# Kernel tuning notes

Measured on AMD Instinct MI355X. Metric: run time of the kernel, lower is better.

Reference implementation:

```python
import math
import jax
import jax.numpy as jnp
from jax import lax
import numpy as np

D_MODEL = 2048
BATCH = 4
SEQ = 2048
DEPTH = 1

MIX_WIDTH = D_MODEL
GDN_HEADS = 8
GDN_HEAD_DIM = 128
GDN_WIDTH = GDN_HEADS * GDN_HEAD_DIM
GDN_CONV = 4
GDN_CHUNK = 64
MOBA_HEADS = 8
MOBA_HEAD_DIM = (MIX_WIDTH - GDN_WIDTH) // MOBA_HEADS
MOBA_WIDTH = MOBA_HEADS * MOBA_HEAD_DIM
MOBA_BLOCK = 256
MOBA_TOPK = 3
MOBA_Q_CHUNK = 32
ROPE_DIM = MOBA_HEAD_DIM // 4
ROPE_THETA = 500000.0
D_FF = 256 * ((8 * D_MODEL // 3 + 255) // 256)
N_MOD = 9
NORM_EPS = 1e-6
IN_COLS = 4 * GDN_WIDTH + 2 * GDN_HEADS + 3 * MOBA_WIDTH


def rms_norm(x, g):
    xf = x.astype(jnp.float32)
    y = xf * lax.rsqrt(jnp.mean(xf * xf, axis=-1, keepdims=True) + NORM_EPS)
    return (y * g.astype(jnp.float32)).astype(x.dtype)


def l2_normalize(x):
    return x * lax.rsqrt(jnp.sum(x * x, axis=-1, keepdims=True) + NORM_EPS)


def swiglu(h, w_gate, w_up, w_down):
    return (jax.nn.silu(h @ w_gate) * (h @ w_up)) @ w_down


def causal_depthwise_conv(x, w):
    K = w.shape[0]
    S = x.shape[1]
    xp = jnp.pad(x, ((0, 0), (K - 1, 0), (0, 0)))
    y = xp[:, 0:S] * w[0]
    for j in range(1, K):
        y = y + xp[:, j:j + S] * w[j]
    return y


def partial_rope(x, pos):
    inv_freq = ROPE_THETA ** (-jnp.arange(0, ROPE_DIM, 2, dtype=jnp.float32) / ROPE_DIM)
    ang = pos.astype(jnp.float32)[:, None] * inv_freq[None, :]
    cos, sin = jnp.cos(ang), jnp.sin(ang)
    x_rot, x_pass = x[..., :ROPE_DIM], x[..., ROPE_DIM:]
    half = ROPE_DIM // 2
    x1 = x_rot[..., :half].astype(jnp.float32)
    x2 = x_rot[..., half:].astype(jnp.float32)
    rot = jnp.concatenate([x1 * cos - x2 * sin, x2 * cos + x1 * sin], axis=-1)
    return jnp.concatenate([rot.astype(x.dtype), x_pass], axis=-1)


def chunked_gated_delta_rule(q, k, v, g, beta):
    B, H, S, dk = q.shape
    dv = v.shape[-1]
    C = GDN_CHUNK
    S_pad = -(-S // C) * C
    pad = S_pad - S
    q, k, v = [jnp.pad(t, ((0, 0), (0, 0), (0, pad), (0, 0))) for t in (q, k, v)]
    g, beta = [jnp.pad(t, ((0, 0), (0, 0), (0, pad))) for t in (g, beta)]
    N = S_pad // C
    q = q * (dk ** -0.5)
    qc = q.reshape(B, H, N, C, dk)
    kc = k.reshape(B, H, N, C, dk)
    vc = v.reshape(B, H, N, C, dv)
    bc = beta.reshape(B, H, N, C)
    G = jnp.cumsum(g.reshape(B, H, N, C), axis=-1)
    tril = jnp.tril(jnp.ones((C, C), dtype=bool))
    strict = jnp.tril(jnp.ones((C, C), dtype=bool), -1)
    decay = jnp.exp(jnp.where(tril, G[..., :, None] - G[..., None, :], -jnp.inf))
    k_beta = kc * bc[..., None]
    v_beta = vc * bc[..., None]
    L = jnp.where(strict, jnp.einsum('bhnid,bhnjd->bhnij', k_beta, kc) * decay, 0.0)
    u = lax.linalg.triangular_solve(L, v_beta, left_side=True, lower=True, unit_diagonal=True)
    w = lax.linalg.triangular_solve(L, k_beta * jnp.exp(G)[..., None], left_side=True, lower=True,
                                    unit_diagonal=True)
    attn_intra = jnp.where(tril, jnp.einsum('bhnid,bhnjd->bhnij', qc, kc) * decay, 0.0)

    def step(state, inp):
        q_i, k_i, u_i, w_i, G_i, A_i = inp
        v_new = u_i - jnp.einsum('bhck,bhkv->bhcv', w_i, state)
        o_i = (jnp.einsum('bhck,bhkv->bhcv', q_i * jnp.exp(G_i)[..., None], state)
               + jnp.einsum('bhcj,bhjv->bhcv', A_i, v_new))
        g_last = G_i[..., -1]
        k_dec = k_i * jnp.exp(g_last[..., None] - G_i)[..., None]
        state = state * jnp.exp(g_last)[..., None, None] + jnp.einsum('bhck,bhcv->bhkv', k_dec, v_new)
        return state, o_i

    xs = tuple(jnp.moveaxis(t, 2, 0) for t in (qc, kc, u, w, G, attn_intra))
    state0 = jnp.zeros((B, H, dk, dv), jnp.float32)
    _, o = lax.scan(step, state0, xs)
    o = jnp.moveaxis(o, 0, 2).reshape(B, H, S_pad, dv)
    return o[:, :, :S]


def gated_deltanet(q, k, v, z, a, b, conv_w, a_log, dt_bias, norm_g):
    B, S, _ = q.shape
    dtype = q.dtype
    qkv = jax.nn.silu(causal_depthwise_conv(jnp.concatenate([q, k, v], axis=-1), conv_w))
    q, k, v = jnp.split(qkv.astype(jnp.float32), 3, axis=-1)
    to_heads = lambda t: t.reshape(B, S, GDN_HEADS, GDN_HEAD_DIM).transpose(0, 2, 1, 3)
    q = l2_normalize(to_heads(q))
    k = l2_normalize(to_heads(k))
    v = to_heads(v)
    beta = jax.nn.sigmoid(b.astype(jnp.float32)).transpose(0, 2, 1)
    g = (-jnp.exp(a_log.astype(jnp.float32))
         * jax.nn.softplus(a.astype(jnp.float32) + dt_bias.astype(jnp.float32))).transpose(0, 2, 1)
    o = chunked_gated_delta_rule(q, k, v, g, beta).transpose(0, 2, 1, 3)
    zf = z.astype(jnp.float32).reshape(B, S, GDN_HEADS, GDN_HEAD_DIM)
    o = rms_norm(o, norm_g) * jax.nn.silu(zf)
    return o.reshape(B, S, GDN_WIDTH).astype(dtype)


def moba_attention(q, k, v):
    B, H, S, hd = q.shape
    S_pad = -(-S // MOBA_BLOCK) * MOBA_BLOCK
    pad = S_pad - S
    q, k, v = [jnp.pad(t, ((0, 0), (0, 0), (0, pad), (0, 0))) for t in (q, k, v)]
    NB = S_pad // MOBA_BLOCK
    top = min(MOBA_TOPK, NB)
    kb = k.reshape(B, H, NB, MOBA_BLOCK, hd)
    vb = v.reshape(B, H, NB, MOBA_BLOCK, hd)
    kmean = jnp.mean(kb.astype(jnp.float32), axis=3)
    NQ = S_pad // MOBA_Q_CHUNK
    q_chunks = jnp.moveaxis(q.reshape(B, H, NQ, MOBA_Q_CHUNK, hd), 2, 0)
    bi = jnp.arange(B)[:, None, None, None]
    hi = jnp.arange(H)[None, :, None, None]
    scale = hd ** -0.5

    def one_chunk(args):
        q_i, ci = args
        qpos = ci * MOBA_Q_CHUNK + jnp.arange(MOBA_Q_CHUNK)
        own = (ci * MOBA_Q_CHUNK) // MOBA_BLOCK
        gate = jnp.einsum('bhqd,bhnd->bhqn', q_i.astype(jnp.float32), kmean)
        gate = jnp.where(jnp.arange(NB) < own, gate, -jnp.inf)
        _, sel = lax.top_k(gate, top)
        valid = jnp.arange(top) < own
        k_sel = kb[bi, hi, sel]
        v_sel = vb[bi, hi, sel]
        k_own = lax.dynamic_index_in_dim(kb, own, axis=2, keepdims=False)
        v_own = lax.dynamic_index_in_dim(vb, own, axis=2, keepdims=False)
        s_sel = jnp.einsum('bhqd,bhqtkd->bhqtk', q_i, k_sel).astype(jnp.float32) * scale
        s_sel = jnp.where(valid[:, None], s_sel, -jnp.inf)
        kpos = own * MOBA_BLOCK + jnp.arange(MOBA_BLOCK)
        s_own = jnp.einsum('bhqd,bhkd->bhqk', q_i, k_own).astype(jnp.float32) * scale
        s_own = jnp.where(kpos[None, :] <= qpos[:, None], s_own, -jnp.inf)
        s = jnp.concatenate([s_sel.reshape(B, H, MOBA_Q_CHUNK, top * MOBA_BLOCK), s_own], axis=-1)
        p = jax.nn.softmax(s, axis=-1).astype(v.dtype)
        p_sel = p[..., :top * MOBA_BLOCK].reshape(B, H, MOBA_Q_CHUNK, top, MOBA_BLOCK)
        p_own = p[..., top * MOBA_BLOCK:]
        return (jnp.einsum('bhqtk,bhqtkd->bhqd', p_sel, v_sel)
                + jnp.einsum('bhqk,bhkd->bhqd', p_own, v_own))

    out = lax.map(one_chunk, (q_chunks, jnp.arange(NQ)))
    out = jnp.moveaxis(out, 0, 2).reshape(B, H, S_pad, hd)
    return out[:, :, :S]


def hybrid_mixer(h, w_in, w_out, conv_w, a_log, dt_bias, norm_g, pos):
    B, S, _ = h.shape
    proj = h @ w_in
    sizes = [GDN_WIDTH] * 4 + [GDN_HEADS] * 2 + [MOBA_WIDTH] * 3
    cuts = [int(v) for v in np.cumsum(sizes)[:-1]]
    gq, gk, gv, gz, ga, gb, mq, mk, mv = jnp.split(proj, cuts, axis=-1)
    y_gdn = gated_deltanet(gq, gk, gv, gz, ga, gb, conv_w, a_log, dt_bias, norm_g)
    to_heads = lambda t: t.reshape(B, S, MOBA_HEADS, MOBA_HEAD_DIM).transpose(0, 2, 1, 3)
    mq = partial_rope(to_heads(mq), pos)
    mk = partial_rope(to_heads(mk), pos)
    y_moba = moba_attention(mq, mk, to_heads(mv)).transpose(0, 2, 1, 3).reshape(B, S, MOBA_WIDTH)
    return jnp.concatenate([y_gdn, y_moba.astype(y_gdn.dtype)], axis=-1) @ w_out


def setup_inputs(seed: int = 0) -> dict:
    key = jax.random.key(seed)
    ks = jax.random.split(key, 24)
    f32 = jnp.float32

    def dense(k, fan_in, shape, gain=1.0):
        return jax.random.normal(k, shape, f32) * (gain * fan_in ** -0.5)

    def gain_vec(k, n):
        return 1.0 + 0.1 * jax.random.normal(k, (DEPTH, n), f32)

    x = jax.random.normal(ks[0], (BATCH, SEQ, D_MODEL), f32)
    c = jax.random.normal(ks[1], (BATCH, D_MODEL), f32)
    w_ada = dense(ks[2], D_MODEL, (DEPTH, D_MODEL, N_MOD * D_MODEL), 0.5)
    b_ada = 0.02 * jax.random.normal(ks[3], (DEPTH, N_MOD * D_MODEL), f32)
    ffn1_pre_g = gain_vec(ks[4], D_MODEL)
    ffn1_post_g = gain_vec(ks[5], D_MODEL)
    ffn1_w_gate = dense(ks[6], D_MODEL, (DEPTH, D_MODEL, D_FF))
    ffn1_w_up = dense(ks[7], D_MODEL, (DEPTH, D_MODEL, D_FF))
    ffn1_w_down = dense(ks[8], D_FF, (DEPTH, D_FF, D_MODEL))
    mix_pre_g = gain_vec(ks[9], D_MODEL)
    mix_post_g = gain_vec(ks[10], D_MODEL)
    w_in = dense(ks[11], D_MODEL, (DEPTH, D_MODEL, IN_COLS))
    gdn_conv_w = dense(ks[12], GDN_CONV, (DEPTH, GDN_CONV, 3 * GDN_WIDTH))
    gdn_a_log = jnp.log(jax.random.uniform(ks[13], (DEPTH, GDN_HEADS), f32, 1.0, 16.0))
    dt = jnp.exp(jax.random.uniform(ks[14], (DEPTH, GDN_HEADS), f32, math.log(1e-3), math.log(1e-1)))
    gdn_dt_bias = dt + jnp.log(-jnp.expm1(-dt))
    gdn_norm_g = gain_vec(ks[15], GDN_HEAD_DIM)
    w_out = dense(ks[16], MIX_WIDTH, (DEPTH, MIX_WIDTH, D_MODEL))
    ffn2_pre_g = gain_vec(ks[17], D_MODEL)
    ffn2_post_g = gain_vec(ks[18], D_MODEL)
    ffn2_w_gate = dense(ks[19], D_MODEL, (DEPTH, D_MODEL, D_FF))
    ffn2_w_up = dense(ks[20], D_MODEL, (DEPTH, D_MODEL, D_FF))
    ffn2_w_down = dense(ks[21], D_FF, (DEPTH, D_FF, D_MODEL))
    return {"x": x, "c": c, "w_ada": w_ada, "b_ada": b_ada,
            "ffn1_pre_g": ffn1_pre_g, "ffn1_post_g": ffn1_post_g,
            "ffn1_w_gate": ffn1_w_gate, "ffn1_w_up": ffn1_w_up, "ffn1_w_down": ffn1_w_down,
            "mix_pre_g": mix_pre_g, "mix_post_g": mix_post_g, "w_in": w_in,
            "gdn_conv_w": gdn_conv_w, "gdn_a_log": gdn_a_log, "gdn_dt_bias": gdn_dt_bias,
            "gdn_norm_g": gdn_norm_g, "w_out": w_out,
            "ffn2_pre_g": ffn2_pre_g, "ffn2_post_g": ffn2_post_g,
            "ffn2_w_gate": ffn2_w_gate, "ffn2_w_up": ffn2_w_up, "ffn2_w_down": ffn2_w_down}


def reference(x, c, w_ada, b_ada, ffn1_pre_g, ffn1_post_g, ffn1_w_gate, ffn1_w_up, ffn1_w_down,
              mix_pre_g, mix_post_g, w_in, gdn_conv_w, gdn_a_log, gdn_dt_bias, gdn_norm_g, w_out,
              ffn2_pre_g, ffn2_post_g, ffn2_w_gate, ffn2_w_up, ffn2_w_down):
    B, S, _ = x.shape
    pos = jnp.arange(S)
    for l in range(DEPTH):
# ... rest of the reference not shown
```

## Files before the change

### kernel.hip

```cpp
#include <hip/hip_runtime.h>
#include <cstdio>
#include <cstdint>
#include <cmath>
namespace pg8 {
#define PG8_LAS __attribute__((address_space(3)))
typedef unsigned short bf16_t;
typedef short bf16x8 __attribute__((ext_vector_type(8)));
typedef float f32x4 __attribute__((ext_vector_type(4)));
typedef unsigned u32x4 __attribute__((ext_vector_type(4)));
constexpr int BM = 256, BK = 64, HALF = 128, HTB = HALF * BK * 2  , STAGE_BYTES = 8 * HTB, NXCD = 8, WGM = 8;

__host__ __device__ __forceinline__ int lds_byte(int r, int c) { const int st = (r >> 4) * 2 + (c >> 5), rr = r & 15, cc = c & 31, ob = rr * 64 + cc * 2; return st * 1024 + (ob ^ (((ob >> 9) & 1) << 5)); }
__host__ __device__ __forceinline__ void stage_rc(int b, int& R, int& C) { const int st = b / 1024, sb = b % 1024, swz = sb ^ (((sb >> 9) & 1) << 5); R = (st >> 1) * 16 + swz / 64; C = (st & 1) * 32 + (swz % 64) / 2; }
__host__ __device__ __forceinline__ int perm32(int rho) { const int n = rho >> 4, i = rho & 15; return 8 * (i >> 2) + 4 * n + (i & 3); }

struct Unit { int pm, pn; };
struct Gemm { const bf16_t* A; const bf16_t* Bt; int M, N, K; };

struct StaticOrder {
    int nM, nN, nwg, G, c;
    __host__ __device__ void init(int M, int N, int G_, int c_) { nM = M / BM; nN = N / BM; nwg = nM * nN; G = G_; c = c_; }
    __host__ __device__ bool next(int i, Unit& u) const {
        const long L = (long)i * G + c; if (L >= nwg) return false;
        int wgid = (int)L; { const int q = nwg / NXCD, r = nwg % NXCD, xcd = wgid % NXCD, off = wgid / NXCD; wgid = (xcd < r ? xcd * (q + 1) : r * (q + 1) + (xcd - r) * q) + off; }
// ... 447 lines not shown
    red[(wave * 4 + 2) * 128 + 2 * lane] = a2.x; red[(wave * 4 + 2) * 128 + 2 * lane + 1] = a2.y;
    red[(wave * 4 + 3) * 128 + 2 * lane] = a3.x; red[(wave * 4 + 3) * 128 + 2 * lane + 1] = a3.y;
    __syncthreads();
    { const int b = tid >> 7, col = tid & 127; float s = A.in[I_BADA][item * 128 + col];
#pragma unroll
      for (int w = 0; w < 8; ++w) s += red[(w * 4 + b) * 128 + col];
      mod[b * NMODC + item * 128 + col] = s; }
    asm volatile("s_waitcnt vmcnt(0)" ::: "memory"); __syncthreads();
    if (tid == 0) { __builtin_amdgcn_fence(__ATOMIC_RELEASE, "agent"); asm volatile("s_waitcnt vmcnt(0)" ::: "memory"); __hip_atomic_fetch_add((unsigned*)(A.ws + WS_CTL) + CW_ADA, 1u, __ATOMIC_RELAXED, __HIP_MEMORY_SCOPE_AGENT); }
    __syncthreads();
}
__device__ __forceinline__ void adaln_wait(const Args& A, unsigned need, int tid) {
    if (tid == 0) { unsigned sp = 0; while (__hip_atomic_load((unsigned*)(A.ws + WS_CTL) + CW_ADA, __ATOMIC_RELAXED, __HIP_MEMORY_SCOPE_AGENT) < need) { __builtin_amdgcn_s_sleep(4); if (++sp > (1u << 22)) break; }
        __builtin_amdgcn_fence(__ATOMIC_ACQUIRE, "agent"); asm volatile("s_waitcnt vmcnt(0)" ::: "memory"); }
    __syncthreads();
}
__device__ __forceinline__ void fill_slot(const Args& A, LAS unsigned char* lds, int tid, int lane, int wave, int sb, int nb, int a0, int nada, int vlo, int vhi, int c1) {
    if (sb < nada) adaln_item(A, a0 + sb, lds, tid, lane, wave);
    LAS float* scr = (LAS float*)(lds + wave * 16640);
    const int sw = sb * NWAVES + wave, nwa = nb * NWAVES, nwl = nada * NWAVES;
    conv_stream(A, vlo + sw, vlo + c1, nwa, scr, lane);
    if (sb >= nada) conv_stream(A, vlo + c1 + (sw - nwl), vhi, nwa - nwl, scr, lane);
}
__device__ __forceinline__ void rope_table(const Args& A, int tid) {
    const int e = (int)blockIdx.x * NTHR + tid;
    if (e < SEQ * 16) { const int pos = e >> 4, i = e & 15;
        const float invf = (float)exp2(-(double)i * (18.931568569324174 / 16.0));
        const float ang = (float)pos * invf; const double ad = (double)ang;
        const double q = rint(ad * 0.63661977236758134308); const double r = ad - q * 1.57079632679489661923; const double r2 = r * r;
        const double sr = r * (1.0 + r2 * (-1.0 / 6 + r2 * (1.0 / 120 + r2 * (-1.0 / 5040 + r2 * (1.0 / 362880 + r2 * (-1.0 / 39916800 + r2 * (1.0 / 6227020800.0)))))));
        const double cr = 1.0 + r2 * (-0.5 + r2 * (1.0 / 24 + r2 * (-1.0 / 720 + r2 * (1.0 / 40320 + r2 * (-1.0 / 3628800 + r2 * (1.0 / 479001600.0))))));
        const int qi = ((int)q) & 3; double sv, cv;
        if (qi == 0) { sv = sr; cv = cr; } else if (qi == 1) { sv = cr; cv = -sr; } else if (qi == 2) { sv = -sr; cv = -cr; } else { sv = -cr; cv = sr; }
        ((f32x2*)(A.ws + WS_ROPE))[e] = (f32x2){(float)cv, (float)sv}; }
}

template <int MODE>
__device__ __forceinline__ void row_pass(const float* xr, const float* Y, float* xo, bf16* H, const float* mod, const float* post_g, int i_ga, float gscale, const float* pre_g, int i_sh, int i_sc, int gw, int NGW, int lane) {
    for (int row = gw; row < M; row += NGW) {
        const int b = row >> 11;
        const GAS f32x4* xp = (const GAS f32x4*)(xr + (size_t)row * DM) + lane;
        f32x4 x[8];
#pragma unroll
        for (int j = 0; j < 8; ++j) x[j] = xp[64 * j];
        if (MODE != 0) {
            const GAS f32x4* yp = (const GAS f32x4*)(Y + (size_t)row * DM) + lane;
            f32x4 y[8]; float ss = 0.f;
#pragma unroll
            for (int j = 0; j < 8; ++j) { y[j] = yp[64 * j]; ss += (y[j].x * y[j].x + y[j].y * y[j].y) + (y[j].z * y[j].z + y[j].w * y[j].w); }
            const float rstd = 1.0f / sqrtf(wave_sum(ss) * (1.0f / DM) + EPS);
            const GAS f32x4* gp = (const GAS f32x4*)post_g + lane; const GAS f32x4* gap = (const GAS f32x4*)(mod + (size_t)b * NMODC + i_ga * DM) + lane;
            GAS f32x4* op = (GAS f32x4*)(xo + (size_t)row * DM) + lane;
#pragma unroll
            for (int j = 0; j < 8; ++j) { const f32x4 g = gp[64 * j], ga = gap[64 * j]; x[j] = x[j] + (gscale * ga) * ((y[j] * rstd) * g); op[64 * j] = x[j]; }
        }
        if (MODE != 2) {
            float ss = 0.f;
#pragma unroll
            for (int j = 0; j < 8; ++j) ss += (x[j].x * x[j].x + x[j].y * x[j].y) + (x[j].z * x[j].z + x[j].w * x[j].w);
            const float rstd = 1.0f / sqrtf(wave_sum(ss) * (1.0f / DM) + EPS);
            const GAS f32x4* gp = (const GAS f32x4*)pre_g + lane; const GAS f32x4* scp = (const GAS f32x4*)(mod + (size_t)b * NMODC + i_sc * DM) + lane; const GAS f32x4* shp = (const GAS f32x4*)(mod + (size_t)b * NMODC + i_sh * DM) + lane;
            GAS v2u* hp = (GAS v2u*)(H + (size_t)row * DM) + lane;
#pragma unroll
            for (int j = 0; j < 8; ++j) { const f32x4 g = gp[64 * j], sc = scp[64 * j], sh = shp[64 * j]; const f32x4 h = ((x[j] * rstd) * g) * (1.0f + sc) + sh;
                v2u o; o.x = pk2(h.x, h.y); o.y = pk2(h.z, h.w); hp[64 * j] = o; }
        }
    }
}

__device__ __forceinline__ void rope_q_phase(const Args& A, int gw, int NGW, int lane) {
    unsigned char* ws = A.ws; bf16* PROJ = (bf16*)(ws + WS_PROJ); const f32x2* rope = (const f32x2*)(ws + WS_ROPE);
    for (int row = gw; row < M; row += NGW) {
        const int s = row & (SEQ - 1);
#pragma unroll
        for (int jj = 0; jj < 2; ++jj) { const int p = lane + 64 * jj, hh = (p >> 4) & 7, i = p & 15;
            bf16* c1 = PROJ + (size_t)row * NIN + PC_MQ + hh * 128 + i; const float x1 = bf2f(c1[0]), x2 = bf2f(c1[16]); const f32x2 cs = rope[s * 16 + i];
            c1[0] = (bf16)f2bf(x1 * cs.x - x2 * cs.y); c1[16] = (bf16)f2bf(x2 * cs.x + x1 * cs.y); }
    }
}
__device__ __forceinline__ void krope_kmean_item(const Args& A, int it, LAS unsigned char* lds, int tid) {
    bf16* PROJ = (bf16*)(A.ws + WS_PROJ); float* KM = (float*)(A.ws + WS_KMEAN); const f32x2* rope = (const f32x2*)(A.ws + WS_ROPE); LAS float* red = (LAS float*)lds;
    const int b = it >> 6, n = (it >> 3) & 7, h = it & 7; const int rg = tid >> 4, c8 = tid & 15;
    float sum[8];
#pragma unroll
    for (int e = 0; e < 8; ++e) sum[e] = 0.f;
    __syncthreads();
#pragma unroll
    for (int rr = 0; rr < 8; ++rr) { const int s = n * 256 + rg * 8 + rr; bf16* p = PROJ + (size_t)(b * SEQ + s) * NIN + PC_MK + h * 128 + 8 * c8;
        v4u v = *(const GAS v4u*)p; float f[8] = {bflo(v.x), bfhi(v.x), bflo(v.y), bfhi(v.y), bflo(v.z), bfhi(v.z), bflo(v.w), bfhi(v.w)};
        const unsigned px = __shfl_xor(v.x, 2), py = __shfl_xor(v.y, 2), pz = __shfl_xor(v.z, 2), pw = __shfl_xor(v.w, 2);
        if (c8 < 4) { const float g[8] = {bflo(px), bfhi(px), bflo(py), bfhi(py), bflo(pz), bfhi(pz), bflo(pw), bfhi(pw)};
#pragma unroll
            for (int e = 0; e < 8; ++e) { const f32x2 cs = rope[s * 16 + (c8 & 1) * 8 + e]; f[e] = (c8 < 2) ? f[e] * cs.x - g[e] * cs.y : f[e] * cs.x + g[e] * cs.y; }
            v.x = pk2(f[0], f[1]); v.y = pk2(f[2], f[3]); v.z = pk2(f[4], f[5]); v.w = pk2(f[6], f[7]); *(GAS v4u*)p = v;
            f[0] = bflo(v.x); f[1] = bfhi(v.x); f[2] = bflo(v.y); f[3] = bfhi(v.y); f[4] = bflo(v.z); f[5] = bfhi(v.z); f[6] = bflo(v.w); f[7] = bfhi(v.w); }
#pragma unroll
        for (int e = 0; e < 8; ++e) sum[e] += f[e]; }
#pragma unroll
    for (int e = 0; e < 8; ++e) red[rg * 128 + 8 * c8 + e] = sum[e];
    __syncthreads();
    if (tid < 128) { float s = 0.f;
#pragma unroll
        for (int g = 0; g < 32; ++g) s += red[g * 128 + tid];
        KM[((b * 8 + h) * 8 + n) * 128 + tid] = s * (1.0f / 256.0f); }
}
namespace gdn {
typedef float f32x16 __attribute__((ext_vector_type(16)));
constexpr int OPS_BYTES = 57344, WF_OFF = 0, QGF_OFF = 16384, KDF_OFF = 32768, AF_OFF = 49152;
constexpr int UF_BYTES = 32768, GZ_BYTES = 16384;
constexpr int IMG_ST = 136;
constexpr int L_KS = 0, L_VS = 32768, L_X = 65536, L_KHI = L_X, L_KLO = L_X + 17408, L_QHI = L_X + 34816, L_LM = L_X, L_AM = L_X + 16384, L_WB = L_QHI, L_SM = L_X + 52224;
__device__ __forceinline__ int crow(int r, int hi) { return (r & 3) + 8 * (r >> 2) + 4 * hi; }
__device__ __forceinline__ unsigned pkbf(float lo, float hi) { return pk2(lo, hi); }

#define LDS_BAR() do { asm volatile("s_waitcnt lgkmcnt(0)" ::: "memory"); __builtin_amdgcn_s_barrier(); asm volatile("" ::: "memory"); } while (0)
constexpr int C32_UP = (DM / 64) * (DFF / 32), C32_OUT = (DM / 64) * (DM / 32), C32_ALL = C32_UP + C32_OUT, L_C32 = 118784;
__device__ __forceinline__ void conv32_item(const Args& A, int j, LAS float* scr, int lane) {
    const float* src; bf16* dst; int ldw;
    if (j < C32_UP) { const int kb = j / (DFF / 32), n0 = (j % (DFF / 32)) * 32; src = A.in[I_F2U] + (size_t)(kb * 64) * DFF + n0; dst = (bf16*)(A.ws + WS_WGU2) + (size_t)(256 * (n0 >> 7) + (n0 & 127) + 128) * DM + kb * 64; ldw = DFF; }
    else { const int jj = j - C32_UP, kb = jj / (DM / 32), n0 = (jj % (DM / 32)) * 32; src = A.in[I_WOUT] + (size_t)(kb * 64) * DM + n0; dst = (bf16*)(A.ws + WS_WOUT) + (size_t)n0 * DM + kb * 64; ldw = DM; }
    const int r8 = lane >> 3, c4 = lane & 7; const GAS f32x4* p = (const GAS f32x4*)(src + (size_t)r8 * ldw + 4 * c4); f32x4 v[8];
#pragma unroll
    for (int i = 0; i < 8; ++i) v[i] = p[(size_t)i * 2 * ldw];
#pragma unroll
    for (int i = 0; i < 8; ++i) { LAS float* d = scr + (8 * i + r8) * 33 + 4 * c4; d[0] = v[i].x; d[1] = v[i].y; d[2] = v[i].z; d[3] = v[i].w; }
    LDS_WAIT(); asm volatile("" ::: "memory");
#pragma unroll
    for (int jq = 0; jq < 4; ++jq) { const int q = lane + 64 * jq, nn = q >> 3, c = q & 7; const LAS float* s = scr + (8 * c) * 33 + nn;
        v4u o; o.x = pk2(s[0 * 33], s[1 * 33]); o.y = pk2(s[2 * 33], s[3 * 33]); o.z = pk2(s[4 * 33], s[5 * 33]); o.w = pk2(s[6 * 33], s[7 * 33]);
        *(GAS v4u*)(dst + (size_t)nn * DM + 8 * c) = o; }
    LDS_WAIT(); asm volatile("" ::: "memory");
}

__device__ __forceinline__ void prep_touch(const Args& A, int item, int th) {
    const int b = item >> 8, h = (item >> 5) & 7, n = item & 31; const int t0 = b * SEQ + n * 64, s0 = n * 64; const bf16* PROJ = (const bf16*)(A.ws + WS_PROJ);
    unsigned sink = 0u;
#pragma unroll
    for (int i = 0; i < 2; ++i) { const int idx = th + 256 * i, row = idx / 6, l6 = idx % 6;
        if (row < 67 && s0 + row - 3 >= 0) sink ^= *(const GAS unsigned*)(PROJ + (size_t)(t0 + row - 3) * NIN + (l6 >> 1) * 1024 + h * 128 + (l6 & 1) * 64); }
    if (th < 128) sink ^= *(const GAS unsigned*)(PROJ + (size_t)(t0 + (th >> 1)) * NIN + PC_GZ + h * 128 + (th & 1) * 64);
    else if (th < 192) sink ^= *(const GAS unsigned*)(PROJ + (size_t)(t0 + th - 128) * NIN + PC_A);
    asm volatile("" :: "v"(sink));
}
__device__ __forceinline__ void prep_item(const Args& A, int item, LAS unsigned char* lds, int tid, int lane, int wave) {
    asm volatile("" : "+v"(tid), "+v"(lane));
    const int b = item >> 8, h = (item >> 5) & 7, n = item & 31; const int t0 = b * SEQ + n * 64, s0 = n * 64;
    unsigned char* ws = A.ws; const bf16* PROJ = (const bf16*)(ws + WS_PROJ);
    unsigned char* ops = ws + WS_OPS + (size_t)item * OPS_BYTES; float* UF = (float*)(ws + WS_UF + (size_t)item * UF_BYTES); bf16* GZ = (bf16*)(ws + WS_GZ + (size_t)item * GZ_BYTES);
    LAS float* ks = (LAS float*)(lds + L_KS); LAS float* vs = (LAS float*)(lds + L_VS);
    LAS bf16* khi = (LAS bf16*)(lds + L_KHI); LAS bf16* klo = (LAS bf16*)(lds + L_KLO); LAS bf16* qhi = (LAS bf16*)(lds + L_QHI);
    LAS float* Lm = (LAS float*)(lds + L_LM); LAS float* Am = (LAS float*)(lds + L_AM); LAS bf16* Wb = (LAS bf16*)(lds + L_WB);
    LAS float* Gs = (LAS float*)(lds + L_SM); LAS float* bs = Gs + 64; LAS float* es = Gs + 128; LAS float* dsx = Gs + 192;
    LDS_BAR();
    if (wave == 0) {
        const float av = bf2f(PROJ[(size_t)(t0 + lane) * NIN + PC_A + h]), bv = bf2f(PROJ[(size_t)(t0 + lane) * NIN + PC_B + h]);
        const float xx = av + A.in[I_DTB][h]; const float sp = fmaxf(xx, 0.f) + log1pf(expf(-fabsf(xx)));
        float G = -expf(A.in[I_ALOG][h]) * sp;
#pragma unroll
        for (int o = 1; o < 64; o <<= 1) { const float t = __shfl_up(G, o); if (lane >= o) G += t; }
        const float Gl = __shfl(G, 63);
        Gs[lane] = G; bs[lane] = 1.0f / (1.0f + expf(-bv)); es[lane] = expf(G); dsx[lane] = expf(Gl - G);
        if (lane == 0) ((float*)(ws + WS_DEC))[item] = expf(Gl);
    }
    v4u zpre[4] = {};
    if (wave >= 4) {
#pragma unroll
        for (int it = 0; it < 4; ++it) { const int e = (tid - 256) + 256 * it; zpre[it] = *(const GAS v4u*)(PROJ + (size_t)(t0 + (e >> 4)) * NIN + PC_GZ + h * 128 + 8 * (e & 15)); } }
    const int r = tid >> 3, cg = tid & 7;
    float qv[16];
    {
#pragma unroll
        for (int mat = 0; mat < 3; ++mat) {
            float acc[16];
#pragma unroll
            for (int i = 0; i < 16; ++i) acc[i] = 0.f;
            const int col = mat * 1024 + h * 128 + 16 * cg;
#pragma unroll
            for (int jj = 0; jj < 4; ++jj) { const bool okr = (s0 + r - 3 + jj) >= 0; const float wm = okr ? 1.0f : 0.0f;
                { const GAS v4u* pp = (const GAS v4u*)(PROJ + (size_t)(okr ? t0 + r - 3 + jj : t0) * NIN + col); const v4u v0 = pp[0], v1 = pp[1];
                    const GAS f32x4* wp = (const GAS f32x4*)(A.in[I_CONVW] + jj * CONVC + col); const f32x4 w0 = wp[0] * wm, w1 = wp[1] * wm, w2 = wp[2] * wm, w3 = wp[3] * wm;
                    acc[0] += w0.x * bflo(v0.x); acc[1] += w0.y * bfhi(v0.x); acc[2] += w0.z * bflo(v0.y); acc[3] += w0.w * bfhi(v0.y);
                    acc[4] += w1.x * bflo(v0.z); acc[5] += w1.y * bfhi(v0.z); acc[6] += w1.z * bflo(v0.w); acc[7] += w1.w * bfhi(v0.w);
                    acc[8] += w2.x * bflo(v1.x); acc[9] += w2.y * bfhi(v1.x); acc[10] += w2.z * bflo(v1.y); acc[11] += w2.w * bfhi(v1.y);
                    acc[12] += w3.x * bflo(v1.z); acc[13] += w3.y * bfhi(v1.z); acc[14] += w3.z * bflo(v1.w); acc[15] += w3.w * bfhi(v1.w); } }
            float ss = 0.f;
#pragma unroll
            for (int i = 0; i < 16; ++i) { acc[i] = silu_fast(acc[i]); ss += acc[i] * acc[i]; }
            if (mat < 2) { ss += __shfl_xor(ss, 1); ss += __shfl_xor(ss, 2); ss += __shfl_xor(ss, 4); const float rn = (1.0f / sqrtf(ss + EPS)) * (mat == 0 ? 0.08838834764831845f : 1.0f);
#pragma unroll
                for (int i = 0; i < 16; ++i) acc[i] *= rn; }
            if (mat == 0) {
#pragma unroll
                for (int i = 0; i < 16; ++i) qv[i] = acc[i];
                unsigned w[8];
#pragma unroll
                for (int i = 0; i < 8; ++i) w[i] = pkbf(acc[2 * i], acc[2 * i + 1]);
                LAS v4u* dst = (LAS v4u*)(qhi + r * IMG_ST + 16 * cg); dst[0] = (v4u){w[0], w[1], w[2], w[3]}; dst[1] = (v4u){w[4], w[5], w[6], w[7]};
            } else if (mat == 1) {
                LAS f32x4* kd = (LAS f32x4*)(ks + r * 128 + 16 * cg);
#pragma unroll
                for (int i = 0; i < 4; ++i) kd[i] = (f32x4){acc[4 * i], acc[4 * i + 1], acc[4 * i + 2], acc[4 * i + 3]};
                unsigned wh[8], wl[8];
#pragma unroll
                for (int i = 0; i < 8; ++i) { const unsigned h0 = f2bf(acc[2 * i]), h1 = f2bf(acc[2 * i + 1]); wh[i] = h0 | (h1 << 16);
                    wl[i] = pkbf(acc[2 * i] - __builtin_bit_cast(float, h0 << 16), acc[2 * i + 1] - __builtin_bit_cast(float, h1 << 16)); }
                LAS v4u* dh = (LAS v4u*)(khi + r * IMG_ST + 16 * cg); dh[0] = (v4u){wh[0], wh[1], wh[2], wh[3]}; dh[1] = (v4u){wh[4], wh[5], wh[6], wh[7]};
                LAS v4u* dl = (LAS v4u*)(klo + r * IMG_ST + 16 * cg); dl[0] = (v4u){wl[0], wl[1], wl[2], wl[3]}; dl[1] = (v4u){wl[4], wl[5], wl[6], wl[7]};
            } else {
                LAS f32x4* vd = (LAS f32x4*)(vs + r * 128 + 16 * cg);
#pragma unroll
                for (int i = 0; i < 4; ++i) vd[i] = (f32x4){acc[4 * i], acc[4 * i + 1], acc[4 * i + 2], acc[4 * i + 3]};
            }
        }
    }
    LDS_BAR();
    { const float e = es[r]; unsigned w[8];
#pragma unroll
      for (int i = 0; i < 8; ++i) w[i] = pkbf(qv[2 * i] * e, qv[2 * i + 1] * e);
      unsigned char* dst = ops + QGF_OFF + ((((r >> 5) * 4 + (cg >> 1)) * 2 + (cg & 1)) * 64 + (r & 31)) * 16;
      *(GAS v4u*)dst = (v4u){w[0], w[1], w[4], w[5]}; *(GAS v4u*)(dst + 512) = (v4u){w[2], w[3], w[6], w[7]}; }
    f32x16 acc = {};
    const int job = wave % 3, mt = job == 0 ? 0 : 1, nt = job == 2 ? 1 : 0; const int r32 = lane & 31, hh = lane >> 5; const bool kkj = wave < 3;
    if (wave < 6) {
        const LAS bf16* Aimg = (wave < 3) ? khi : qhi;
#pragma unroll
        for (int ksx = 0; ksx < 8; ++ksx) {
            const bf16x8 a = *(const LAS bf16x8*)(Aimg + (32 * mt + r32) * IMG_ST + 16 * ksx + 8 * hh);
            const bf16x8 bh = *(const LAS bf16x8*)(khi + (32 * nt + r32) * IMG_ST + 16 * ksx + 8 * hh);
            acc = __builtin_amdgcn_mfma_f32_32x32x16_bf16(a, bh, acc, 0, 0, 0);
            if (wave < 3) {
                const bf16x8 al = *(const LAS bf16x8*)(klo + (32 * mt + r32) * IMG_ST + 16 * ksx + 8 * hh);
                const bf16x8 bl = *(const LAS bf16x8*)(klo + (32 * nt + r32) * IMG_ST + 16 * ksx + 8 * hh);
                acc = __builtin_amdgcn_mfma_f32_32x32x16_bf16(a, bl, acc, 0, 0, 0);
                acc = __builtin_amdgcn_mfma_f32_32x32x16_bf16(al, bh, acc, 0, 0, 0);
            }
        }
    }
    LDS_BAR();
    if (wave < 6) { const int j = 32 * nt + r32; const float Gj = Gs[j];
#pragma unroll
        for (int rg = 0; rg < 16; ++rg) { const int i = 32 * mt + crow(rg, hh); const float d = __builtin_amdgcn_exp2f((Gs[i] - Gj) * 1.4426950408889634f);
            if (kkj) Lm[i * 64 + j] = (j < i) ? bs[i] * acc[rg] * d : 0.f;
            else Am[i * 64 + j] = (j <= i) ? acc[rg] * d : 0.f; } }
    LDS_BAR();
    if (wave < 4) {
        float x[64]; const int c2 = tid; int lz; asm volatile("v_mov_b32 %0, 0" : "=v"(lz));
#pragma unroll
        for (int i = 0; i < 64; ++i) x[i] = bs[i + lz] * ((c2 < 128) ? vs[i * 128 + c2] : ks[i * 128 + (c2 - 128)] * es[i + lz]);
        f32x4 lc[16], ln[16];
#pragma unroll
        for (int j4 = 0; j4 < 16; ++j4) { lc[j4] = (f32x4){0.f, 0.f, 0.f, 0.f}; ln[j4] = lc[j4]; }
        lc[0] = *(const LAS f32x4*)(Lm + 64 + lz);
#pragma unroll
        for (int i = 1; i < 64; ++i) {
            if (i + 1 < 64) {
#pragma unroll
                for (int j4 = 0; j4 < (i + 4) / 4; ++j4) ln[j4] = *(const LAS f32x4*)(Lm + (i + 1) * 64 + 4 * j4 + lz); }
            __builtin_amdgcn_sched_barrier(0);
            f32x2 a0 = {0.f, 0.f}, a1 = {0.f, 0.f};
#pragma unroll
            for (int j4 = 0; j4 < (i + 3) / 4; ++j4) { const f32x4 l = lc[j4];
                a0 += (f32x2){l.x, l.y} * (f32x2){x[4 * j4], x[4 * j4 + 1]}; a1 += (f32x2){l.z, l.w} * (f32x2){x[4 * j4 + 2], x[4 * j4 + 3]}; }
            x[i] -= (a0.x + a0.y) + (a1.x + a1.y);
            __builtin_amdgcn_sched_barrier(0);
#pragma unroll
            for (int j4 = 0; j4 < 16; ++j4) lc[j4] = ln[j4];
        }
        if (c2 < 128) { const int w = c2 >> 5, c = c2 & 31;
#pragma unroll
            for (int m2 = 0; m2 < 2; ++m2)
#pragma unroll
                for (int rq = 0; rq < 4; ++rq)
#pragma unroll
                    for (int hi = 0; hi < 2; ++hi) { const int tb = 32 * m2 + 8 * rq + 4 * hi;
                        *(GAS f32x4*)(UF + ((((w * 2 + m2) * 4 + rq) * 64 + c + 32 * hi) * 4)) = (f32x4){x[tb], x[tb + 1], x[tb + 2], x[tb + 3]}; }
        } else { const int dk = c2 - 128;
#pragma unroll
            for (int i = 0; i < 64; ++i) Wb[i * 128 + dk] = (bf16)f2bf(-x[i]); }
    } else {
        const int ht = tid - 256;
#pragma unroll
        for (int it = 0; it < 2; ++it) { const int e = ht + 256 * it, c = e & 127, tg = e >> 7; float kv[16];
#pragma unroll
            for (int xk = 0; xk < 16; ++xk) kv[xk] = ks[(16 * tg + xk) * 128 + c] * dsx[16 * tg + xk];
            unsigned char* dst = ops + KDF_OFF + ((((c >> 5) * 2 + (tg >> 1)) * 2 + (tg & 1)) * 64 + (c & 31)) * 16;
            *(GAS v4u*)dst = (v4u){pkbf(kv[0], kv[1]), pkbf(kv[2], kv[3]), pkbf(kv[8], kv[9]), pkbf(kv[10], kv[11])};
            *(GAS v4u*)(dst + 512) = (v4u){pkbf(kv[4], kv[5]), pkbf(kv[6], kv[7]), pkbf(kv[12], kv[13]), pkbf(kv[14], kv[15])}; }
#pragma unroll
        for (int it = 0; it < 2; ++it) { const int e = ht + 256 * it, ln = e & 63, f = e >> 6, s = f & 1, kb = (f >> 1) & 1, m2 = f >> 2; v4u o = {0u, 0u, 0u, 0u};
            if (!(m2 == 0 && kb == 1)) { const LAS float* ap = Am + (32 * m2 + (ln & 31)) * 64 + 32 * kb + 16 * s + 4 * (ln >> 5); const f32x4 a0 = *(const LAS f32x4*)ap, a1 = *(const LAS f32x4*)(ap + 8);
                o = (v4u){pkbf(a0.x, a0.y), pkbf(a0.z, a0.w), pkbf(a1.x, a1.y), pkbf(a1.z, a1.w)}; }
            *(GAS v4u*)(ops + AF_OFF + e * 16) = o; }
#pragma unroll
        for (int it = 0; it < 4; ++it) { const int e = ht + 256 * it, tok = e >> 4, c8 = e & 15;
            const v4u z = zpre[it]; const f32x4 g0 = *(const GAS f32x4*)(A.in[I_GNORM] + 8 * c8), g1 = *(const GAS f32x4*)(A.in[I_GNORM] + 8 * c8 + 4);
            v4u o; o.x = pkbf(silu_fast(bflo(z.x)) * g0.x, silu_fast(bfhi(z.x)) * g0.y); o.y = pkbf(silu_fast(bflo(z.y)) * g0.z, silu_fast(bfhi(z.y)) * g0.w);
            o.z = pkbf(silu_fast(bflo(z.z)) * g1.x, silu_fast(bfhi(z.z)) * g1.y); o.w = pkbf(silu_fast(bflo(z.w)) * g1.z, silu_fast(bfhi(z.w)) * g1.w);
            *(GAS v4u*)(GZ + tok * 128 + 8 * c8) = o; }
        if (item + (int)gridDim.x < NB * GDH * 32) prep_touch(A, item + (int)gridDim.x, ht);
    }
    LDS_BAR();
    { const LAS v4u* src = (const LAS v4u*)(Wb + r * 128 + 16 * cg); const v4u a = src[0], c = src[1];
      unsigned char* dst = ops + WF_OFF + ((((r >> 5) * 4 + (cg >> 1)) * 2 + (cg & 1)) * 64 + (r & 31)) * 16;
      *(GAS v4u*)dst = (v4u){a.x, a.y, c.x, c.y}; *(GAS v4u*)(dst + 512) = (v4u){a.z, a.w, c.z, c.w}; }
}

constexpr int SC_BUF0 = 0, SC_BUF1 = OPS_BYTES, SC_OB = 2 * OPS_BYTES, OB_ST = 132;
__device__ __forceinline__ void scan_unit(const Args& A, int bh, LAS unsigned char* lds, int tid, int lane, int wave) {
    unsigned char* ws = A.ws; const int b = bh >> 3, h = bh & 7;
    const unsigned char* ops0 = ws + WS_OPS + (size_t)(bh * 32) * OPS_BYTES; const float* UF0 = (const float*)(ws + WS_UF + (size_t)(bh * 32) * UF_BYTES);
    const bf16* GZ0 = (const bf16*)(ws + WS_GZ + (size_t)(bh * 32) * GZ_BYTES); const float* DEC = (const float*)(ws + WS_DEC) + bh * 32; bf16* YMIX = (bf16*)(ws + WS_YMIX);
    LAS float* Ob = (LAS float*)(lds + SC_OB);
    const bool helper = wave >= 4; const int hw = wave - 4, ht = tid - 256;
#define GDN_DMA(n_) do { const unsigned char* src_ = ops0 + (size_t)(n_) * OPS_BYTES; const int bo_ = ((n_) & 1) ? SC_BUF1 : SC_BUF0; \
        _Pragma("unroll") for (int p_ = 0; p_ < 14; ++p_) __builtin_amdgcn_global_load_lds((const unsigned*)(src_ + (hw * 14 + p_) * 1024 + lane * 16), (LAS unsigned*)(lds + bo_ + (hw * 14 + p_) * 1024), 16, 0, 0); } while (0)
    __syncthreads();
    if (helper) { GDN_DMA(0); asm volatile("s_waitcnt vmcnt(0)" ::: "memory"); }
    __builtin_amdgcn_s_barrier(); asm volatile("" ::: "memory");
    if (helper) {
        const int tok = ht >> 2, part = ht & 3;
        GDN_DMA(1);
        const GAS v4u* gzp0 = (const GAS v4u*)(GZ0 + tok * 128 + 32 * part); v4u z0 = gzp0[0], z1 = gzp0[1], z2 = gzp0[2], z3 = gzp0[3];
        for (int n = 0; n < 32; ++n) {
            asm volatile("" ::: "memory"); __builtin_amdgcn_s_barrier(); asm volatile("" ::: "memory");
            asm volatile("s_waitcnt vmcnt(0)" ::: "memory"); asm volatile("" : "+v"(z0), "+v"(z1), "+v"(z2), "+v"(z3));
            __builtin_amdgcn_s_barrier(); asm volatile("" ::: "memory");
            if (n + 2 < 32) GDN_DMA(n + 2);
            f32x4 o[8]; float ss = 0.f;
#pragma unroll
            for (int i = 0; i < 8; ++i) { o[i] = *(const LAS f32x4*)(Ob + tok * OB_ST + 32 * part + 4 * i); ss += (o[i].x * o[i].x + o[i].y * o[i].y) + (o[i].z * o[i].z + o[i].w * o[i].w); }
            ss += __shfl_xor(ss, 1); ss += __shfl_xor(ss, 2);
            const float rstd = 1.0f / sqrtf(ss * (1.0f / 128.0f) + EPS);
            const unsigned zz[16] = {z0.x, z0.y, z0.z, z0.w, z1.x, z1.y, z1.z, z1.w, z2.x, z2.y, z2.z, z2.w, z3.x, z3.y, z3.z, z3.w}; unsigned yw[16];
#pragma unroll
            for (int i = 0; i < 8; ++i) { yw[2 * i] = pk2(o[i].x * rstd * bflo(zz[2 * i]), o[i].y * rstd * bfhi(zz[2 * i])); yw[2 * i + 1] = pk2(o[i].z * rstd * bflo(zz[2 * i + 1]), o[i].w * rstd * bfhi(zz[2 * i + 1])); }
            GAS v4u* yp = (GAS v4u*)(YMIX + (size_t)(b * SEQ + n * 64 + tok) * DM + h * 128 + 32 * part);
            yp[0] = (v4u){yw[0], yw[1], yw[2], yw[3]}; yp[1] = (v4u){yw[4], yw[5], yw[6], yw[7]}; yp[2] = (v4u){yw[8], yw[9], yw[10], yw[11]}; yp[3] = (v4u){yw[12], yw[13], yw[14], yw[15]};
            if (n + 1 < 32) { const GAS v4u* gzp = (const GAS v4u*)(GZ0 + (size_t)(n + 1) * 8192 + tok * 128 + 32 * part); z0 = gzp[0]; z1 = gzp[1]; z2 = gzp[2]; z3 = gzp[3]; }
        }
    } else {
        f32x16 S[4];
#pragma unroll
        for (int i = 0; i < 4; ++i) S[i] = (f32x16){};
        f32x4 u[2][4];
        { const GAS f32x4* up = (const GAS f32x4*)(UF0 + (size_t)(wave * 2) * 1024) + lane;
#pragma unroll
          for (int m2 = 0; m2 < 2; ++m2)
#pragma unroll
              for (int rq = 0; rq < 4; ++rq) u[m2][rq] = up[(m2 * 4 + rq) * 64]; }
        const int w = wave, c = lane & 31, hi = lane >> 5;
        const int decv = __builtin_bit_cast(int, DEC[lane & 31]);
#define GDN_SF(kb_, s_) ({ v4u t_; t_.x = pk2(S[kb_][8 * (s_)], S[kb_][8 * (s_) + 1]); t_.y = pk2(S[kb_][8 * (s_) + 2], S[kb_][8 * (s_) + 3]); t_.z = pk2(S[kb_][8 * (s_) + 4], S[kb_][8 * (s_) + 5]); t_.w = pk2(S[kb_][8 * (s_) + 6], S[kb_][8 * (s_) + 7]); __builtin_bit_cast(bf16x8, t_); })
#define GDN_LD44(dst, base_, f0_, f1_) do { _Pragma("unroll") for (int i_ = 0; i_ < 4; ++i_) { dst[i_] = *(const LAS bf16x8*)(buf + (base_) + ((f0_) + i_) * 1024 + lane * 16); dst[4 + i_] = *(const LAS bf16x8*)(buf + (base_) + ((f1_) + i_) * 1024 + lane * 16); } } while (0)
#define GDN_SB() __builtin_amdgcn_sched_barrier(0)
        for (int n = 0; n < 32; ++n) {
            const LAS unsigned char* buf = lds + ((n & 1) ? SC_BUF1 : SC_BUF0);
            const float dec = __builtin_bit_cast(float, __builtin_amdgcn_readlane(decv, n));
            bf16x8 fa[8], fb[8];
            GDN_LD44(fa, WF_OFF, 0, 8); GDN_LD44(fb, WF_OFF, 4, 12); GDN_SB();
            f32x16 vn[2];
#pragma unroll
            for (int m2 = 0; m2 < 2; ++m2) vn[m2] = (f32x16){};
#pragma unroll
            for (int i = 0; i < 4; ++i) { const bf16x8 Sf = GDN_SF(i >> 1, i & 1); vn[0] = __builtin_amdgcn_mfma_f32_32x32x16_bf16(fa[i], Sf, vn[0], 0, 0, 0); vn[1] = __builtin_amdgcn_mfma_f32_32x32x16_bf16(fa[4 + i], Sf, vn[1], 0, 0, 0); }
            GDN_SB(); GDN_LD44(fa, QGF_OFF, 0, 8); GDN_SB();
#pragma unroll
            for (int i = 0; i < 4; ++i) { const bf16x8 Sf = GDN_SF(2 + (i >> 1), i & 1); vn[0] = __builtin_amdgcn_mfma_f32_32x32x16_bf16(fb[i], Sf, vn[0], 0, 0, 0); vn[1] = __builtin_amdgcn_mfma_f32_32x32x16_bf16(fb[4 + i], Sf, vn[1], 0, 0, 0); }
            GDN_SB(); GDN_LD44(fb, QGF_OFF, 4, 12); GDN_SB();
#pragma unroll
            for (int m2 = 0; m2 < 2; ++m2)
#pragma unroll
                for (int rg = 0; rg < 16; ++rg) vn[m2][rg] += u[m2][rg >> 2][rg & 3];
            bf16x8 Vf[2][2];
// ... 392 lines not shown
```

Measured before the change: 1.526 ms.

## Split conv prep by matrix across waves with register sliding-window reuse

```diff
diff --git a/kernel.hip b/kernel.hip
--- a/kernel.hip
+++ b/kernel.hip
@@ -623,7 +623,7 @@
     LAS float* Lm = (LAS float*)(lds + L_LM); LAS float* Am = (LAS float*)(lds + L_AM); LAS bf16* Wb = (LAS bf16*)(lds + L_WB);
     LAS float* Gs = (LAS float*)(lds + L_SM); LAS float* bs = Gs + 64; LAS float* es = Gs + 128; LAS float* dsx = Gs + 192;
     LDS_BAR();
-    if (wave == 0) {
+    if (wave == 6) {
         const float av = bf2f(PROJ[(size_t)(t0 + lane) * NIN + PC_A + h]), bv = bf2f(PROJ[(size_t)(t0 + lane) * NIN + PC_B + h]);
         const float xx = av + A.in[I_DTB][h]; const float sp = fmaxf(xx, 0.f) + log1pf(expf(-fabsf(xx)));
         float G = -expf(A.in[I_ALOG][h]) * sp;
@@ -638,22 +638,28 @@
 #pragma unroll
         for (int it = 0; it < 4; ++it) { const int e = (tid - 256) + 256 * it; zpre[it] = *(const GAS v4u*)(PROJ + (size_t)(t0 + (e >> 4)) * NIN + PC_GZ + h * 128 + 8 * (e & 15)); } }
     const int r = tid >> 3, cg = tid & 7;
-    float qv[16];
-    {
-#pragma unroll
-        for (int mat = 0; mat < 3; ++mat) {
-            float acc[16];
+    const int mat = wave >> 1, cgn = tid & 7, rg4 = (tid & 127) >> 3;
+    float qv[4][16];
+    if (wave < 6) {
+        const int col = mat * 1024 + h * 128 + 16 * cgn;
+        f32x4 wt[4][4];
+#pragma unroll
+        for (int jj = 0; jj < 4; ++jj) { const GAS f32x4* wp = (const GAS f32x4*)(A.in[I_CONVW] + jj * CONVC + col); wt[jj][0] = wp[0]; wt[jj][1] = wp[1]; wt[jj][2] = wp[2]; wt[jj][3] = wp[3]; }
+        v4u in0[7], in1[7];
+#pragma unroll
+        for (int k = 0; k < 7; ++k) { const int row = 4 * rg4 - 3 + k; const bool okr = (s0 + row) >= 0;
+            const GAS v4u* pp = (const GAS v4u*)(PROJ + (size_t)(okr ? t0 + row : t0) * NIN + col); const v4u a0 = pp[0], a1 = pp[1];
+            in0[k] = okr ? a0 : (v4u){0u, 0u, 0u, 0u}; in1[k] = okr ? a1 : (v4u){0u, 0u, 0u, 0u}; }
+#pragma unroll
+        for (int rr = 0; rr < 4; ++rr) { const int row = 4 * rg4 + rr; float acc[16];
 #pragma unroll
             for (int i = 0; i < 16; ++i) acc[i] = 0.f;
-            const int col = mat * 1024 + h * 128 + 16 * cg;
-#pragma unroll
-            for (int jj = 0; jj < 4; ++jj) { const bool okr = (s0 + r - 3 + jj) >= 0; const float wm = okr ? 1.0f : 0.0f;
-                { const GAS v4u* pp = (const GAS v4u*)(PROJ + (size_t)(okr ? t0 + r - 3 + jj : t0) * NIN + col); const v4u v0 = pp[0], v1 = pp[1];
-                    const GAS f32x4* wp = (const GAS f32x4*)(A.in[I_CONVW] + jj * CONVC + col); const f32x4 w0 = wp[0] * wm, w1 = wp[1] * wm, w2 = wp[2] * wm, w3 = wp[3] * wm;
-                    acc[0] += w0.x * bflo(v0.x); acc[1] += w0.y * bfhi(v0.x); acc[2] += w0.z * bflo(v0.y); acc[3] += w0.w * bfhi(v0.y);
-                    acc[4] += w1.x * bflo(v0.z); acc[5] += w1.y * bfhi(v0.z); acc[6] += w1.z * bflo(v0.w); acc[7] += w1.w * bfhi(v0.w);
-                    acc[8] += w2.x * bflo(v1.x); acc[9] += w2.y * bfhi(v1.x); acc[10] += w2.z * bflo(v1.y); acc[11] += w2.w * bfhi(v1.y);
-                    acc[12] += w3.x * bflo(v1.z); acc[13] += w3.y * bfhi(v1.z); acc[14] += w3.z * bflo(v1.w); acc[15] += w3.w * bfhi(v1.w); } }
+#pragma unroll
+            for (int jj = 0; jj < 4; ++jj) { const v4u v0 = in0[rr + jj], v1 = in1[rr + jj]; const f32x4 w0 = wt[jj][0], w1 = wt[jj][1], w2 = wt[jj][2], w3 = wt[jj][3];
+                acc[0] += w0.x * bflo(v0.x); acc[1] += w0.y * bfhi(v0.x); acc[2] += w0.z * bflo(v0.y); acc[3] += w0.w * bfhi(v0.y);
+                acc[4] += w1.x * bflo(v0.z); acc[5] += w1.y * bfhi(v0.z); acc[6] += w1.z * bflo(v0.w); acc[7] += w1.w * bfhi(v0.w);
+                acc[8] += w2.x * bflo(v1.x); acc[9] += w2.y * bfhi(v1.x); acc[10] += w2.z * bflo(v1.y); acc[11] += w2.w * bfhi(v1.y);
+                acc[12] += w3.x * bflo(v1.z); acc[13] += w3.y * bfhi(v1.z); acc[14] += w3.z * bflo(v1.w); acc[15] += w3.w * bfhi(v1.w); }
             float ss = 0.f;
 #pragma unroll
             for (int i = 0; i < 16; ++i) { acc[i] = silu_fast(acc[i]); ss += acc[i] * acc[i]; }
@@ -662,34 +668,36 @@
                 for (int i = 0; i < 16; ++i) acc[i] *= rn; }
             if (mat == 0) {
 #pragma unroll
-                for (int i = 0; i < 16; ++i) qv[i] = acc[i];
+                for (int i = 0; i < 16; ++i) qv[rr][i] = acc[i];
                 unsigned w[8];
 #pragma unroll
                 for (int i = 0; i < 8; ++i) w[i] = pkbf(acc[2 * i], acc[2 * i + 1]);
-                LAS v4u* dst = (LAS v4u*)(qhi + r * IMG_ST + 16 * cg); dst[0] = (v4u){w[0], w[1], w[2], w[3]}; dst[1] = (v4u){w[4], w[5], w[6], w[7]};
+                LAS v4u* dst = (LAS v4u*)(qhi + row * IMG_ST + 16 * cgn); dst[0] = (v4u){w[0], w[1], w[2], w[3]}; dst[1] = (v4u){w[4], w[5], w[6], w[7]};
             } else if (mat == 1) {
-                LAS f32x4* kd = (LAS f32x4*)(ks + r * 128 + 16 * cg);
+                LAS f32x4* kd = (LAS f32x4*)(ks + row * 128 + 16 * cgn);
 #pragma unroll
                 for (int i = 0; i < 4; ++i) kd[i] = (f32x4){acc[4 * i], acc[4 * i + 1], acc[4 * i + 2], acc[4 * i + 3]};
                 unsigned wh[8], wl[8];
 #pragma unroll
                 for (int i = 0; i < 8; ++i) { const unsigned h0 = f2bf(acc[2 * i]), h1 = f2bf(acc[2 * i + 1]); wh[i] = h0 | (h1 << 16);
                     wl[i] = pkbf(acc[2 * i] - __builtin_bit_cast(float, h0 << 16), acc[2 * i + 1] - __builtin_bit_cast(float, h1 << 16)); }
-                LAS v4u* dh = (LAS v4u*)(khi + r * IMG_ST + 16 * cg); dh[0] = (v4u){wh[0], wh[1], wh[2], wh[3]}; dh[1] = (v4u){wh[4], wh[5], wh[6], wh[7]};
-                LAS v4u* dl = (LAS v4u*)(klo + r * IMG_ST + 16 * cg); dl[0] = (v4u){wl[0], wl[1], wl[2], wl[3]}; dl[1] = (v4u){wl[4], wl[5], wl[6], wl[7]};
+                LAS v4u* dh = (LAS v4u*)(khi + row * IMG_ST + 16 * cgn); dh[0] = (v4u){wh[0], wh[1], wh[2], wh[3]}; dh[1] = (v4u){wh[4], wh[5], wh[6], wh[7]};
+                LAS v4u* dl = (LAS v4u*)(klo + row * IMG_ST + 16 * cgn); dl[0] = (v4u){wl[0], wl[1], wl[2], wl[3]}; dl[1] = (v4u){wl[4], wl[5], wl[6], wl[7]};
             } else {
-                LAS f32x4* vd = (LAS f32x4*)(vs + r * 128 + 16 * cg);
+                LAS f32x4* vd = (LAS f32x4*)(vs + row * 128 + 16 * cgn);
 #pragma unroll
                 for (int i = 0; i < 4; ++i) vd[i] = (f32x4){acc[4 * i], acc[4 * i + 1], acc[4 * i + 2], acc[4 * i + 3]};
             }
         }
     }
     LDS_BAR();
-    { const float e = es[r]; unsigned w[8];
-#pragma unroll
-      for (int i = 0; i < 8; ++i) w[i] = pkbf(qv[2 * i] * e, qv[2 * i + 1] * e);
-      unsigned char* dst = ops + QGF_OFF + ((((r >> 5) * 4 + (cg >> 1)) * 2 + (cg & 1)) * 64 + (r & 31)) * 16;
-      *(GAS v4u*)dst = (v4u){w[0], w[1], w[4], w[5]}; *(GAS v4u*)(dst + 512) = (v4u){w[2], w[3], w[6], w[7]}; }
+    if (wave < 2) {
+#pragma unroll
+        for (int rr = 0; rr < 4; ++rr) { const int row = 4 * rg4 + rr; const float e = es[row]; unsigned w[8];
+#pragma unroll
+            for (int i = 0; i < 8; ++i) w[i] = pkbf(qv[rr][2 * i] * e, qv[rr][2 * i + 1] * e);
+            unsigned char* dst = ops + QGF_OFF + ((((row >> 5) * 4 + (cgn >> 1)) * 2 + (cgn & 1)) * 64 + (row & 31)) * 16;
+            *(GAS v4u*)dst = (v4u){w[0], w[1], w[4], w[5]}; *(GAS v4u*)(dst + 512) = (v4u){w[2], w[3], w[6], w[7]}; } }
     f32x16 acc = {};
     const int job = wave % 3, mt = job == 0 ? 0 : 1, nt = job == 2 ? 1 : 0; const int r32 = lane & 31, hh = lane >> 5; const bool kkj = wave < 3;
     if (wave < 6) {
```

Measured after the change: 1.518 ms (median of 2 runs). No clear change (-0.5%).
